# Performance work log

Hardware: AMD Instinct MI355X
Metric: run time of the kernel (lower is better)

The kernel has to match this reference:

```python
import math
import jax
import jax.numpy as jnp
from jax import lax
import numpy as np

D_MODEL = 2048
BATCH = 2
SEQ = 4096
DEPTH = 4
DEC_BATCH = 8
DEC_SEQ = 4096

N_MIXERS = 4
GRID_W = 64
PLE_DIM = 256
EPS = 1e-6
NEG_INF = -1e30

D_FF = 5632
FFN_CONV = 3

NA_HEADS = 16
NA_HEAD_DIM = D_MODEL // NA_HEADS
NA_WIN_R = 8
NA_WIN_C = 16

SG_CHUNK = 128
SG_WIDTH = D_MODEL
SG_GROUPS = 16
SG_GROUP_DIM = SG_WIDTH // SG_GROUPS

GDN_QK_HEADS = 16
GDN_V_HEADS = 32
GDN_DK = 128
GDN_DV = 128
GDN_CONV = 3
GDN_CHUNK = 64
GDN_QK_WIDTH = GDN_QK_HEADS * GDN_DK
GDN_V_WIDTH = GDN_V_HEADS * GDN_DV
GDN_CONV_WIDTH = 2 * GDN_QK_WIDTH + GDN_V_WIDTH
GDN_IN_WIDTH = GDN_CONV_WIDTH + GDN_V_WIDTH + 4 * GDN_V_HEADS

S5_GROUP_DIM = 16
S5_GROUPS = D_MODEL // S5_GROUP_DIM
S5_STATE = 64
S5_CHUNK = 128

N_NA = len(range(0, DEPTH, N_MIXERS))
N_SG = len(range(1, DEPTH, N_MIXERS))
N_GDN = len(range(2, DEPTH, N_MIXERS))
N_S5 = len(range(3, DEPTH, N_MIXERS))


def rmsnorm(x, g):
    xf = x.astype(jnp.float32)
    y = xf * lax.rsqrt(jnp.mean(xf * xf, axis=-1, keepdims=True) + EPS)
    return (y * g.astype(jnp.float32)).astype(x.dtype)


def l2norm(t):
    return t * lax.rsqrt(jnp.sum(t * t, axis=-1, keepdims=True) + EPS)


def dwconv_centred(x, w):
    width = w.shape[0]
    half = width // 2
    seq = x.shape[1]
    xp = jnp.pad(x, ((0, 0), (half, half), (0, 0)))
    return sum(xp[:, k:k + seq] * w[k] for k in range(width))


def neighbourhood_attention(h, w_qkv, w_o, rpb):
    bsz, seq, _ = h.shape
    rows = seq // GRID_W
    win_r = min(NA_WIN_R, rows)
    q, k, v = jnp.split(h @ w_qkv, 3, axis=-1)
    grid = lambda t: t.reshape(bsz, rows, GRID_W, NA_HEADS, NA_HEAD_DIM)
    q, k, v = grid(q) * NA_HEAD_DIM ** -0.5, grid(k), grid(v)
    row_start = np.clip(np.arange(rows) - win_r // 2, 0, rows - win_r)
    cols = np.arange(GRID_W)
    col_start = np.clip(cols - NA_WIN_C // 2, 0, GRID_W - NA_WIN_C)
    col_valid = (cols[None, :] >= col_start[:, None]) & (cols[None, :] < col_start[:, None] + NA_WIN_C)
    dc_idx = np.clip(cols[None, :] - cols[:, None] + NA_WIN_C - 1, 0, 2 * NA_WIN_C - 2)
    bias_c = jnp.where(col_valid, rpb[:, :, dc_idx].astype(jnp.float32), NEG_INF)
    bias_c = jnp.transpose(bias_c, (0, 2, 1, 3))
    dr_idx = row_start[:, None] + np.arange(win_r)[None, :] - np.arange(rows)[:, None] + NA_WIN_R - 1

    def one_row(args):
        q_r, r0, dri = args
        k_w = lax.dynamic_slice_in_dim(k, r0, win_r, axis=1)
        v_w = lax.dynamic_slice_in_dim(v, r0, win_r, axis=1)
        s = jnp.einsum('bqhd,bajhd->bhqaj', q_r, k_w, preferred_element_type=jnp.float32)
        s = s + jnp.take(bias_c, dri, axis=2)
        pr = jax.nn.softmax(s.reshape(bsz, NA_HEADS, GRID_W, win_r * GRID_W), axis=-1).reshape(s.shape)
        return jnp.einsum('bhqaj,bajhd->bqhd', pr.astype(v.dtype), v_w)

    out = lax.map(one_row, (jnp.moveaxis(q, 1, 0), jnp.asarray(row_start, jnp.int32), jnp.asarray(dr_idx, jnp.int32)))
    out = jnp.moveaxis(out, 0, 1).reshape(bsz, seq, D_MODEL)
    return out @ w_o


def spatial_gating(h, w_in, sg_norm, w_s, b_s, w_o):
    bsz, seq, _ = h.shape
    n = seq // SG_CHUNK
    u, v = jnp.split(jax.nn.gelu(h @ w_in), 2, axis=-1)
    v = rmsnorm(v, sg_norm).reshape(bsz, n, SG_CHUNK, SG_GROUPS, SG_GROUP_DIM)
    mixed = jnp.einsum('gts,bnsgc->bntgc', w_s, v) + b_s.T[:, :, None]
    return (u * mixed.reshape(bsz, seq, SG_WIDTH)) @ w_o


def gated_delta_scan(q, k, v, g, beta):
    bsz, seq = q.shape[:2]
    n = seq // GDN_CHUNK
    rep = GDN_V_HEADS // GDN_QK_HEADS
    tri_incl = np.tril(np.ones((GDN_CHUNK, GDN_CHUNK), bool))
    tri_strict = np.tril(np.ones((GDN_CHUNK, GDN_CHUNK), bool), -1)
    eye = jnp.eye(GDN_CHUNK, dtype=jnp.float32)

    def chunks(t):
        return jnp.moveaxis(t.reshape(bsz, n, GDN_CHUNK, *t.shape[2:]), 1, 0)

    def tr(t):
        return jnp.swapaxes(t, -1, -2)

    def step(state, inp):
        qc, kc, vc, gc, bc = inp
        qh = jnp.swapaxes(jnp.repeat(qc, rep, axis=2), 1, 2)
        kh = jnp.swapaxes(jnp.repeat(kc, rep, axis=2), 1, 2)
        vh = jnp.swapaxes(vc, 1, 2)
        gam = jnp.cumsum(jnp.swapaxes(gc, 1, 2), axis=-1)
        bet = jnp.swapaxes(bc, 1, 2)
        decay = jnp.exp(jnp.where(tri_incl, gam[..., :, None] - gam[..., None, :], -jnp.inf))
        m = jnp.where(tri_strict, (kh @ tr(kh)) * decay, 0.0) * bet[..., :, None]
        e_gam = jnp.exp(gam)
        rhs = jnp.concatenate([kh * (bet * e_gam)[..., None], vh * bet[..., None]], axis=-1)
        sol = lax.linalg.triangular_solve(eye + m, rhs, left_side=True, lower=True, unit_diagonal=True)
        w_mat, u_val = sol[..., :GDN_DK], sol[..., GDN_DK:]
        u = u_val - w_mat @ state
        o = (qh * e_gam[..., None]) @ state + ((qh @ tr(kh)) * decay) @ u
        k_dec = kh * jnp.exp(gam[..., -1:] - gam)[..., None]
        new_state = e_gam[..., -1][..., None, None] * state + tr(k_dec) @ u
        return new_state, o

    state0 = jnp.zeros((bsz, GDN_V_HEADS, GDN_DK, GDN_DV), jnp.float32)
    _, o = lax.scan(step, state0, (chunks(q), chunks(k), chunks(v), chunks(g), chunks(beta)))
    return jnp.transpose(o, (1, 0, 3, 2, 4)).reshape(bsz, seq, GDN_V_HEADS, GDN_DV)


def gated_deltanet(h, w_in, conv_w, a_log, dt_bias, out_norm, w_o):
    bsz, seq, _ = h.shape
    proj = h @ w_in
    qkv = jax.nn.silu(dwconv_centred(proj[..., :GDN_CONV_WIDTH], conv_w)).astype(jnp.float32)
    z = proj[..., GDN_CONV_WIDTH:GDN_CONV_WIDTH + GDN_V_WIDTH]
    ab = proj[..., GDN_CONV_WIDTH + GDN_V_WIDTH:].astype(jnp.float32).reshape(bsz, seq, 2, 2, GDN_V_HEADS)
    q = l2norm(qkv[..., :GDN_QK_WIDTH].reshape(bsz, seq, GDN_QK_HEADS, GDN_DK)) * GDN_DK ** -0.5
    k = l2norm(qkv[..., GDN_QK_WIDTH:2 * GDN_QK_WIDTH].reshape(bsz, seq, GDN_QK_HEADS, GDN_DK))
    v = qkv[..., 2 * GDN_QK_WIDTH:].reshape(bsz, seq, GDN_V_HEADS, GDN_DV)
    decay_rate = jnp.exp(a_log.astype(jnp.float32))
    g = -decay_rate * jax.nn.softplus(ab[:, :, :, 0] + dt_bias.astype(jnp.float32))
    beta = jax.nn.sigmoid(ab[:, :, :, 1])
    o_fwd = gated_delta_scan(q, k, v, g[:, :, 0], beta[:, :, 0])
    o_bwd = jnp.flip(gated_delta_scan(jnp.flip(q, 1), jnp.flip(k, 1), jnp.flip(v, 1),
                                      jnp.flip(g[:, :, 1], 1), jnp.flip(beta[:, :, 1], 1)), 1)
    zg = jax.nn.silu(z.astype(jnp.float32).reshape(bsz, seq, GDN_V_HEADS, GDN_DV))
    o = rmsnorm(o_fwd + o_bwd, out_norm) * zg
    return o.reshape(bsz, seq, GDN_V_WIDTH).astype(h.dtype) @ w_o


def s5_direction(u, a_re, a_im, log_dt, b_re, b_im, c_re, c_im):
    bsz, seq = u.shape[:2]
    n = seq // S5_CHUNK
    f32 = jnp.float32
    lam = lax.complex(a_re.astype(f32), a_im.astype(f32))
    dt = jnp.exp(log_dt.astype(f32))[:, None]
    a_bar = jnp.exp(lam * dt)
    b_bar = ((a_bar - 1.0) / lam)[..., None] * lax.complex(b_re.astype(f32), b_im.astype(f32))
    c = lax.complex(c_re.astype(f32), c_im.astype(f32))
    bu = jnp.einsum('gpc,bsgc->bsgp', b_bar, u.astype(jnp.complex64))
    bu = jnp.moveaxis(bu.reshape(bsz, n, S5_CHUNK, S5_GROUPS, S5_STATE), 1, 0)
    a_elems = jnp.broadcast_to(a_bar, (bsz, S5_CHUNK, S5_GROUPS, S5_STATE))
    powers = jnp.exp(lam[None] * dt[None] * jnp.arange(1, S5_CHUNK + 1, dtype=f32)[:, None, None])

    def binop(e1, e2):
        return (e2[0] * e1[0], e2[0] * e1[1] + e2[1])

    def step(x_prev, bu_c):
        _, xs = lax.associative_scan(binop, (a_elems, bu_c), axis=1)
        xs = xs + powers[None] * x_prev[:, None]
        y = jnp.einsum('gcp,blgp->blgc', c, xs).real
        return xs[:, -1], y

    x0 = jnp.zeros((bsz, S5_GROUPS, S5_STATE), jnp.complex64)
    _, ys = lax.scan(step, x0, bu)
    return jnp.moveaxis(ys, 0, 1).reshape(bsz, seq, S5_GROUPS, S5_GROUP_DIM)


def s5_mixer(h, a_re, a_im, log_dt, b_re, b_im, c_re, c_im, d_skip, w_glu):
    bsz, seq, _ = h.shape
    hf = h.astype(jnp.float32)
    u = hf.reshape(bsz, seq, S5_GROUPS, S5_GROUP_DIM)
    y_f = s5_direction(u, a_re[0], a_im[0], log_dt[0], b_re[0], b_im[0], c_re[0], c_im[0])
    y_b = jnp.flip(s5_direction(jnp.flip(u, 1), a_re[1], a_im[1], log_dt[1], b_re[1], b_im[1], c_re[1], c_im[1]), 1)
    y = (y_f + y_b).reshape(bsz, seq, D_MODEL) + d_skip * hf
    y = jax.nn.gelu(y).astype(h.dtype)
    a, b = jnp.split(y @ w_glu, 2, axis=-1)
    return a * jax.nn.sigmoid(b)


def conv_glu_ffn(h, w_gu, conv_w, conv_b, w_down):
    gate, up = jnp.split(h @ w_gu, 2, axis=-1)
    gate = dwconv_centred(gate, conv_w) + conv_b
    return (jax.nn.silu(gate) * up) @ w_down


def trunk(x, p, w):
    for i in range(DEPTH):
        kind, j = i % N_MIXERS, i // N_MIXERS
        h = rmsnorm(x, w['norm_mix'][i])
        if kind == 0:
            mix = neighbourhood_attention(h, w['na_w_qkv'][j], w['na_w_o'][j], w['na_rpb'][j])
        elif kind == 1:
            mix = spatial_gating(h, w['sg_w_in'][j], w['sg_norm'][j], w['sg_w_s'][j], w['sg_b_s'][j], w['sg_w_o'][j])
        elif kind == 2:
            mix = gated_deltanet(h, w['gdn_w_in'][j], w['gdn_conv_w'][j], w['gdn_a_log'][j], w['gdn_dt_bias'][j],
                                 w['gdn_out_norm'][j], w['gdn_w_o'][j])
        else:
            mix = s5_mixer(h, w['s5_a_re'][j], w['s5_a_im'][j], w['s5_log_dt'][j], w['s5_b_re'][j], w['s5_b_im'][j],
                           w['s5_c_re'][j], w['s5_c_im'][j], w['s5_d'][j], w['s5_w_glu'][j])
        x = x + mix
# ... rest of the reference not shown
```

## Files before the change

kernel.hip:

```cpp
#include <hip/hip_runtime.h>
#include <cstdio>
#include <cstdint>
#define XB_TMO      128
#define XB_XCNT(j)  (256  + 64 * (j))
#define XB_XSUB(j)  (1280 + 64 * (j))
#define XB_XGEN(j)  (2304 + 64 * (j))
#define XB_TOP      3328
#define XB_TOPGEN   3392
#define XCD_BAR_WORDS 3456
#define XB_SPIN_CAP (1u << 18)
#define LAS __attribute__((address_space(3)))

__device__ __forceinline__ unsigned xb_ld(unsigned* p)              { return __hip_atomic_load(p, __ATOMIC_RELAXED, __HIP_MEMORY_SCOPE_AGENT); }
__device__ __forceinline__ unsigned xb_add(unsigned* p, unsigned v) { return __hip_atomic_fetch_add(p, v, __ATOMIC_RELAXED, __HIP_MEMORY_SCOPE_AGENT); }
__device__ __forceinline__ unsigned xb_xcc_id() { return (unsigned)__builtin_amdgcn_s_getreg((3 << 11) | 20) & 0xFu; }
#define XB_SPIN(cond, bar) do { unsigned _sp = 0; while (cond) { __builtin_amdgcn_s_sleep(1); \
    if ((++_sp & 255u) == 0u) { if (xb_ld(&(bar)[XB_TMO])) break; if (_sp > XB_SPIN_CAP) { atomicAdd(&(bar)[XB_TMO], 1u); break; } } } } while (0)

struct XcdBarrier {
    unsigned* bar; unsigned x;
    volatile LAS unsigned* st;
};

__device__ __forceinline__ XcdBarrier xcd_barrier_post(unsigned* bar, volatile LAS unsigned* st) {
// ... 789 lines not shown
    for (int task = blockIdx.x * 8 + w; task < NSEQ * 128; task += gridDim.x * 8) {
        const int seq = task >> 7, gr = task & 127;
        for (int dir = 0; dir < 2; ++dir) {
            const int dg = dir * 128 + gr;
            const float are = a->in[22][dg * 64 + lane], aim = a->in[23][dg * 64 + lane], dt = expf(a->in[24][dg]);
            const float er = expf(are * dt); float sn, cs; sincosf(aim * dt, &sn, &cs);
            const float abr = er * cs, abi = er * sn;
            const float den = 1.0f / (are * are + aim * aim);
            const float cr = ((abr - 1.0f) * are + abi * aim) * den, ci = (abi * are - (abr - 1.0f) * aim) * den;
            float Br[16], Bi[16];
#pragma unroll
            for (int c = 0; c < 16; ++c) { const float bre = a->in[25][((size_t)dg * 64 + lane) * 16 + c], bim = a->in[26][((size_t)dg * 64 + lane) * 16 + c]; Br[c] = cr * bre - ci * bim; Bi[c] = cr * bim + ci * bre; }
            const int oc = lane & 15, tb = lane >> 4;
            float Cr[64], Ci[64];
#pragma unroll
            for (int p = 0; p < 64; ++p) { Cr[p] = a->in[27][((size_t)dg * 16 + oc) * 64 + p]; Ci[p] = a->in[28][((size_t)dg * 16 + oc) * 64 + p]; }
            const float dsk = a->in[29][gr * 16 + oc];
            float xr = 0.f, xi = 0.f;
            for (int blk = 0; blk < SEQ / 16; ++blk) {
                { const int tt = lane >> 2, c4 = (lane & 3) * 4, step = blk * 16 + tt, pos = dir ? SEQ - 1 - step : step; const size_t row = (size_t)seq * SEQ + pos;
                  const f32x4 xv = *(const f32x4*)(X + row * D + gr * 16 + c4); const f32x4 gm = *(const f32x4*)(gmix + gr * 16 + c4); const float rsd = rstd_of(rs[row]);
                  *(LAS f32x4*)(U + tt * 16 + c4) = xv * gm * rsd; }
                __builtin_amdgcn_wave_barrier();
                for (int tt = 0; tt < 16; ++tt) {
                    float bur = 0.f, bui = 0.f;
#pragma unroll
                    for (int c = 0; c < 16; c += 4) { const f32x4 u4 = *(const LAS f32x4*)(U + tt * 16 + c);
#pragma unroll
                        for (int e = 0; e < 4; ++e) { bur += Br[c + e] * u4[e]; bui += Bi[c + e] * u4[e]; } }
                    const float nr = abr * xr - abi * xi + bur, ni = abr * xi + abi * xr + bui; xr = nr; xi = ni;
                    XS[(tt * 64 + lane) * 2] = xr; XS[(tt * 64 + lane) * 2 + 1] = xi;
                }
                __builtin_amdgcn_wave_barrier();
                for (int i = 0; i < 4; ++i) {
                    const int t = tb * 4 + i; float y = 0.f;
#pragma unroll
                    for (int p = 0; p < 64; p += 2) { const f32x4 x2 = *(const LAS f32x4*)(XS + (t * 64 + p) * 2); y += Cr[p] * x2[0] - Ci[p] * x2[1] + Cr[p + 1] * x2[2] - Ci[p + 1] * x2[3]; }
                    const int step = blk * 16 + t, pos = dir ? SEQ - 1 - step : step; const size_t row = (size_t)seq * SEQ + pos;
                    if (dir == 0) YF[row * D + gr * 16 + oc] = y;
                    else { const float yt = y + YF[row * D + gr * 16 + oc] + dsk * U[t * 16 + oc]; Y[row * D + gr * 16 + oc] = f2bf(geluf_(yt)); }
                }
                __builtin_amdgcn_wave_barrier();
            }
        }
    }
}

__device__ __forceinline__ void final_norm(ArgsCP a, const rs_t* rs) {
    const int tid = tidx(), w = tid >> 6, lane = tid & 63; const float* g = a->in[7];
    for (int row = blockIdx.x * 8 + w; row < T; row += gridDim.x * 8) {
        const float s = rstd_of(rs[row]);
#pragma unroll
        for (int q = 0; q < 8; ++q) { const int c = (q * 64 + lane) * 4; f32x4 v = *(const f32x4*)(a->out + (size_t)row * D + c); const f32x4 gv = *(const f32x4*)(g + c); v = v * gv * s; *(f32x4*)(a->out + (size_t)row * D + c) = v; }
    }
}


namespace gdn {
typedef short s16x8 __attribute__((ext_vector_type(8)));
typedef short s16x4 __attribute__((ext_vector_type(4)));
constexpr int QS = 0, QPITCH = 272;
constexpr int KS = QS + 64 * QPITCH;
constexpr int VS = KS + 64 * QPITCH;
constexpr int WS_ = VS + 64 * QPITCH;
constexpr int KT = WS_ + 64 * QPITCH, KTPITCH = 144;
constexpr int MB = KT + 128 * KTPITCH, MPITCH = 144;
constexpr int A2 = MB + 64 * MPITCH;
constexpr int MD = A2 + 64 * MPITCH;
constexpr int DV = MD + 4 * 16 * 17 * 4, DVPITCH = 40;
constexpr int TB = DV + 4 * 16 * DVPITCH;
constexpr int LDS_END = TB + 5 * 256;
static_assert(LDS_END <= LDS_STAGE, "gdn lds");

__device__ __forceinline__ s16x8 mk8(unsigned a, unsigned b, unsigned c, unsigned d) { u32x4 v; v.x = a; v.y = b; v.z = c; v.w = d; return __builtin_bit_cast(s16x8, v); }
__device__ __forceinline__ s16x8 cat8(u32x2 lo, u32x2 hi) { return mk8(lo.x, lo.y, hi.x, hi.y); }
__device__ __forceinline__ s16x4 mk4(unsigned a, unsigned b) { u32x2 v; v.x = a; v.y = b; return __builtin_bit_cast(s16x4, v); }

__device__ __forceinline__ void scan(LAS unsigned char* lds, const bf16_t* QK, const bf16_t* VP, const float* GB, bf16_t* OF, bf16_t* OB, int nseq) {
    const int tid = tidx(), w = __builtin_amdgcn_readfirstlane(tid >> 6), lane = tid & 63;
#define GDN_FRESH() int ln_ = lane; asm volatile("" : "+v"(ln_)); const int g = ln_ >> 4, n = ln_ & 15;
    LAS float* gam = (LAS float*)(lds + TB); LAS float* eg = gam + 64; LAS float* bg = gam + 128; LAS float* bt = gam + 192; LAS float* dl = gam + 256;
    const int nunits = nseq * 64;
    for (int unit = blockIdx.x; unit < nunits; unit += gridDim.x) {
        const int seq = unit >> 6, h = (unit >> 1) & 31, dir = unit & 1, hq = h >> 1;
        bf16_t* OD = dir ? OB : OF;
        f32x4 S[8];
#pragma unroll
        for (int i = 0; i < 8; ++i) S[i] = (f32x4){0.f, 0.f, 0.f, 0.f};
        u32x4 pq[2], pk[2], pv[2]; float pg = 0.f, pb = 0.f;
#define GDN_LOADG(c) do { _Pragma("unroll") for (int i_ = 0; i_ < 2; ++i_) { const int p_ = tid + 512 * i_, ir_ = p_ >> 4, c16_ = (p_ & 15) * 8; \
            const int st_ = (c) * 64 + ir_, pos_ = dir ? SEQ - 1 - st_ : st_; const size_t row_ = (size_t)seq * SEQ + pos_; \
            pq[i_] = *(const u32x4*)(QK + row_ * 4096 + hq * 128 + c16_); pk[i_] = *(const u32x4*)(QK + row_ * 4096 + 2048 + hq * 128 + c16_); pv[i_] = *(const u32x4*)(VP + row_ * 4096 + h * 128 + c16_); } \
            if (tid < 64) { const int st_ = (c) * 64 + tid, pos_ = dir ? SEQ - 1 - st_ : st_; const size_t row_ = (size_t)seq * SEQ + pos_; pg = GB[row_ * 128 + dir * 64 + h]; pb = GB[row_ * 128 + dir * 64 + 32 + h]; } } while (0)
#define GDN_STORE() do { _Pragma("unroll") for (int i_ = 0; i_ < 2; ++i_) { const int p_ = tid + 512 * i_, ir_ = p_ >> 4, c16_ = (p_ & 15) * 8; \
            *(LAS u32x4*)(lds + QS + ir_ * QPITCH + c16_ * 2) = pq[i_]; *(LAS u32x4*)(lds + KS + ir_ * QPITCH + c16_ * 2) = pk[i_]; *(LAS u32x4*)(lds + VS + ir_ * QPITCH + c16_ * 2) = pv[i_]; \
            const unsigned kw_[4] = {pk[i_].x, pk[i_].y, pk[i_].z, pk[i_].w}; \
            _Pragma("unroll") for (int e_ = 0; e_ < 4; ++e_) { *(LAS bf16_t*)(lds + KT + (c16_ + 2 * e_) * KTPITCH + ir_ * 2) = (bf16_t)(kw_[e_] & 0xffffu); *(LAS bf16_t*)(lds + KT + (c16_ + 2 * e_ + 1) * KTPITCH + ir_ * 2) = (bf16_t)(kw_[e_] >> 16); } } \
            if (tid < 64) { float gs_ = pg; _Pragma("unroll") for (int o_ = 1; o_ < 64; o_ <<= 1) { const float t_ = __shfl_up(gs_, o_); if (lane >= o_) gs_ += t_; } \
                const float gl_ = __shfl(gs_, 63), e_ = __expf(gs_); gam[tid] = gs_; eg[tid] = e_; bg[tid] = pb * e_; bt[tid] = pb; dl[tid] = __expf(gl_ - gs_); } } while (0)
        GDN_LOADG(0);
        __syncthreads();
        GDN_STORE();
        __syncthreads();
        for (int c = 0; c < 64; ++c) {
            { GDN_FRESH() const int rb = w & 3, cbp = w >> 2;
#pragma unroll
              for (int cc = 0; cc < 2; ++cc) { const int cb = cbp * 2 + cc;
                  f32x4 a1 = (f32x4){0.f, 0.f, 0.f, 0.f}, a2 = a1;
#pragma unroll
                  for (int ks = 0; ks < 4; ++ks) {
                      const s16x8 ak = *(const LAS s16x8*)(lds + KS + (16 * rb + n) * QPITCH + (32 * ks + 8 * g) * 2);
                      const s16x8 aq = *(const LAS s16x8*)(lds + QS + (16 * rb + n) * QPITCH + (32 * ks + 8 * g) * 2);
                      const s16x8 bk = *(const LAS s16x8*)(lds + KS + (16 * cb + n) * QPITCH + (32 * ks + 8 * g) * 2);
                      a1 = __builtin_amdgcn_mfma_f32_16x16x32_bf16(ak, bk, a1, 0, 0, 0);
                      a2 = __builtin_amdgcn_mfma_f32_16x16x32_bf16(aq, bk, a2, 0, 0, 0); }
                  const int j = 16 * cb + n; const float gj = gam[j];
#pragma unroll
                  for (int e = 0; e < 4; ++e) { const int i = 16 * rb + 4 * g + e; const float d = __expf(fminf(gam[i] - gj, 0.f));
                      const float mm = (j < i) ? a1[e] * d * bt[i] : 0.f, am = (j <= i) ? a2[e] * d : 0.f;
                      *(LAS bf16_t*)(lds + MB + i * MPITCH + j * 2) = f2bf(mm); *(LAS bf16_t*)(lds + A2 + i * MPITCH + j * 2) = f2bf(am);
                      if (cb == rb) *(LAS float*)(lds + MD + ((rb * 16 + 4 * g + e) * 17 + n) * 4) = mm; } } }
            __syncthreads();
            if (w < 4) { GDN_FRESH() const LAS float* N = (const LAS float*)(lds + MD + w * 16 * 17 * 4); float y[16];
#pragma unroll
                for (int j = 15; j >= 0; --j) { float s = (j == n) ? 1.f : 0.f;
#pragma unroll
                    for (int i = j + 1; i < 16; ++i) s -= y[i] * N[i * 17 + j];
                    y[j] = s; }
                float y4[4];
#pragma unroll
                for (int e = 0; e < 4; ++e) { float v = y[0];
#pragma unroll
                    for (int q = 1; q < 16; ++q) v = (4 * g + e == q) ? y[q] : v;
                    y4[e] = v; }
                u32x2 dv; dv.x = pk2(y4[0], y4[1]); dv.y = pk2(y4[2], y4[3]);
                *(LAS u32x2*)(lds + DV + (w * 16 + n) * DVPITCH + 4 * g * 2) = dv; }
            __syncthreads();
            f32x4 xw[4], u[4];
            { GDN_FRESH()
#pragma unroll
            for (int b = 0; b < 4; ++b) {
                f32x4 aw, au;
#pragma unroll
                for (int e = 0; e < 4; ++e) { const int i = 16 * b + 4 * g + e;
                    aw[e] = bf2f(*(const LAS bf16_t*)(lds + KS + i * QPITCH + (16 * w + n) * 2)) * bg[i];
                    au[e] = bf2f(*(const LAS bf16_t*)(lds + VS + i * QPITCH + (16 * w + n) * 2)) * bt[i]; }
#pragma unroll
                for (int j = 0; j < 4; ++j) if (j < b) {
                    const s16x4 am = *(const LAS s16x4*)(lds + MB + (16 * b + n) * MPITCH + (16 * j + 4 * g) * 2);
                    const s16x4 bw = mk4(pk2(xw[j][0], xw[j][1]) ^ 0x80008000u, pk2(xw[j][2], xw[j][3]) ^ 0x80008000u);
                    const s16x4 bu = mk4(pk2(u[j][0], u[j][1]) ^ 0x80008000u, pk2(u[j][2], u[j][3]) ^ 0x80008000u);
                    aw = __builtin_amdgcn_mfma_f32_16x16x16bf16_1k(am, bw, aw, 0, 0, 0);
                    au = __builtin_amdgcn_mfma_f32_16x16x16bf16_1k(am, bu, au, 0, 0, 0); }
                const s16x4 ad = *(const LAS s16x4*)(lds + DV + (b * 16 + n) * DVPITCH + 4 * g * 2);
                xw[b] = __builtin_amdgcn_mfma_f32_16x16x16bf16_1k(ad, mk4(pk2(aw[0], aw[1]), pk2(aw[2], aw[3])), (f32x4){0.f, 0.f, 0.f, 0.f}, 0, 0, 0);
                u[b]  = __builtin_amdgcn_mfma_f32_16x16x16bf16_1k(ad, mk4(pk2(au[0], au[1]), pk2(au[2], au[3])), (f32x4){0.f, 0.f, 0.f, 0.f}, 0, 0, 0);
#pragma unroll
                for (int e = 0; e < 4; ++e) *(LAS bf16_t*)(lds + WS_ + (16 * b + 4 * g + e) * QPITCH + (16 * w + n) * 2) = f2bf(xw[b][e]);
                __builtin_amdgcn_sched_barrier(0);
            } }
            __syncthreads();
            if (c + 1 < 64) GDN_LOADG(c + 1);
            s16x8 Sb[4];
#pragma unroll
            for (int ks = 0; ks < 4; ++ks) Sb[ks] = mk8(pk2(S[2 * ks][0], S[2 * ks][1]), pk2(S[2 * ks][2], S[2 * ks][3]), pk2(S[2 * ks + 1][0], S[2 * ks + 1][1]), pk2(S[2 * ks + 1][2], S[2 * ks + 1][3]));
            { GDN_FRESH()
#pragma unroll
            for (int rb = 0; rb < 4; ++rb) {
#pragma unroll
                for (int ks = 0; ks < 4; ++ks) {
                    const LAS unsigned char* wp = lds + WS_ + (16 * rb + n) * QPITCH + (32 * ks + 4 * g) * 2;
                    const s16x8 aw = cat8(*(const LAS u32x2*)wp, *(const LAS u32x2*)(wp + 32));
                    const u32x4 sv = __builtin_bit_cast(u32x4, Sb[ks]);
                    const s16x8 sneg = mk8(sv.x ^ 0x80008000u, sv.y ^ 0x80008000u, sv.z ^ 0x80008000u, sv.w ^ 0x80008000u);
                    u[rb] = __builtin_amdgcn_mfma_f32_16x16x32_bf16(aw, sneg, u[rb], 0, 0, 0); }
                __builtin_amdgcn_sched_barrier(0); } }
            s16x8 Ub[2], Ud[2];
            { GDN_FRESH()
#pragma unroll
            for (int ks = 0; ks < 2; ++ks) {
                Ub[ks] = mk8(pk2(u[2 * ks][0], u[2 * ks][1]), pk2(u[2 * ks][2], u[2 * ks][3]), pk2(u[2 * ks + 1][0], u[2 * ks + 1][1]), pk2(u[2 * ks + 1][2], u[2 * ks + 1][3]));
                const f32x4 d0 = *(const LAS f32x4*)(dl + 32 * ks + 4 * g), d1 = *(const LAS f32x4*)(dl + 32 * ks + 16 + 4 * g);
                Ud[ks] = mk8(pk2(u[2 * ks][0] * d0[0], u[2 * ks][1] * d0[1]), pk2(u[2 * ks][2] * d0[2], u[2 * ks][3] * d0[3]),
                             pk2(u[2 * ks + 1][0] * d1[0], u[2 * ks + 1][1] * d1[1]), pk2(u[2 * ks + 1][2] * d1[2], u[2 * ks + 1][3] * d1[3])); } }
            { GDN_FRESH()
#pragma unroll
            for (int rb = 0; rb < 4; ++rb) { f32x4 oa = (f32x4){0.f, 0.f, 0.f, 0.f}, o2 = oa;
#pragma unroll
                for (int ks = 0; ks < 4; ++ks) { const LAS unsigned char* qp = lds + QS + (16 * rb + n) * QPITCH + (32 * ks + 4 * g) * 2;
                    o2 = __builtin_amdgcn_mfma_f32_16x16x32_bf16(cat8(*(const LAS u32x2*)qp, *(const LAS u32x2*)(qp + 32)), Sb[ks], o2, 0, 0, 0); }
#pragma unroll
                for (int ks = 0; ks < 2; ++ks) { const LAS unsigned char* ap = lds + A2 + (16 * rb + n) * MPITCH + (32 * ks + 4 * g) * 2;
                    oa = __builtin_amdgcn_mfma_f32_16x16x32_bf16(cat8(*(const LAS u32x2*)ap, *(const LAS u32x2*)(ap + 32)), Ub[ks], oa, 0, 0, 0); }
#pragma unroll
                for (int e = 0; e < 4; ++e) { const int i = 16 * rb + 4 * g + e, st = c * 64 + i, pos = dir ? SEQ - 1 - st : st;
                    OD[((size_t)seq * SEQ + pos) * 4096 + h * 128 + 16 * w + n] = f2bf(eg[i] * o2[e] + oa[e]); }
                __builtin_amdgcn_sched_barrier(0); } }
            { GDN_FRESH() const float egl = eg[63];
#pragma unroll
              for (int sb = 0; sb < 8; ++sb) { f32x4 acc = S[sb] * egl;
#pragma unroll
                  for (int ks = 0; ks < 2; ++ks) { const LAS unsigned char* kp = lds + KT + (16 * sb + n) * KTPITCH + (32 * ks + 4 * g) * 2;
                      acc = __builtin_amdgcn_mfma_f32_16x16x32_bf16(cat8(*(const LAS u32x2*)kp, *(const LAS u32x2*)(kp + 32)), Ud[ks], acc, 0, 0, 0); }
                  S[sb] = acc; __builtin_amdgcn_sched_barrier(0); } }
            __syncthreads();
            if (c + 1 < 64) GDN_STORE();
            __syncthreads();
        }
#undef GDN_LOADG
#undef GDN_STORE
#undef GDN_FRESH
    }
}
}

namespace na {
typedef short s16x8 __attribute__((ext_vector_type(8)));
constexpr int VPITCH = 288;
constexpr int VRING = 0, RPB = 512 * VPITCH;
constexpr int LDS_END = RPB + 15 * 31 * 4 + 4;
__device__ __forceinline__ s16x8 mk8(unsigned a, unsigned b, unsigned c, unsigned d) { u32x4 v; v.x = a; v.y = b; v.z = c; v.w = d; return __builtin_bit_cast(s16x8, v); }

__device__ __forceinline__ void attention(ArgsCP a, LAS unsigned char* lds, const bf16_t* QKV, bf16_t* AO) {
    const int tid = tidx(), w = __builtin_amdgcn_readfirstlane(tid >> 6), lane = tid & 63, g = lane >> 4, n = lane & 15;
    const int j = w & 3, hh = w >> 2;
    const int c0 = min(max(16 * j - 8, 0), 32), qcol = 16 * j + n, cs = min(max(qcol - 8, 0), 48);
    LAS float* rpbs = (LAS float*)(lds + RPB);
    const int nitems = NSEQ * 16 * 64, G = gridDim.x;
    const int per = (nitems + G - 1) / G, it0 = blockIdx.x * per, it1 = min(nitems, it0 + per);
    int cur_sh = -1, have_lo = 0, have_hi = 0;
    const unsigned vbase = (unsigned)(size_t)(lds + VRING);
    for (int it = it0; it < it1; ++it) {
        const int sh = it >> 6, r = it & 63, seq = sh >> 4, h = sh & 15, r0 = min(max(r - 4, 0), 56);
        const size_t tbase = (size_t)seq * SEQ;
        __syncthreads();
        if (sh != cur_sh) { cur_sh = sh; have_lo = have_hi = 0; for (int i = tid; i < 15 * 31; i += NTHR) rpbs[i] = a->in[10][h * 465 + i]; }
        { int lo = r0, hi = r0 + 8; if (have_hi > lo && have_lo <= lo) lo = have_hi;
          for (int kr = lo; kr < hi; ++kr) {
#pragma unroll
              for (int i = 0; i < 2; ++i) { const int p = tid + 512 * i, col = p >> 4, c16 = (p & 15) * 8;
                  const u32x4 v = *(const u32x4*)(QKV + (tbase + kr * 64 + col) * 6144 + 4096 + h * 128 + c16);
                  *(LAS u32x4*)(lds + VRING + ((kr & 7) * 64 + col) * VPITCH + c16 * 2) = v; } }
          have_lo = r0; have_hi = r0 + 8; }
        s16x8 qf[4];
        { const bf16_t* qp = QKV + (tbase + r * 64 + qcol) * 6144 + h * 128 + 8 * g;
#pragma unroll
          for (int ks = 0; ks < 4; ++ks) qf[ks] = *(const s16x8*)(qp + 32 * ks); }
        f32x4 sacc[16];
        const bf16_t* kp0 = QKV + (tbase + r0 * 64 + c0 + n) * 6144 + 2048 + h * 128 + 8 * g;
#pragma unroll
        for (int kb = 0; kb < 16; ++kb) {
            const bf16_t* kp = kp0 + (size_t)((kb >> 1) * 64 + (kb & 1) * 16) * 6144;
            s16x8 kf[4];
#pragma unroll
            for (int ks = 0; ks < 4; ++ks) kf[ks] = *(const s16x8*)(kp + 32 * ks);
            f32x4 acc = (f32x4){0.f, 0.f, 0.f, 0.f};
#pragma unroll
            for (int ks = 0; ks < 4; ++ks) acc = __builtin_amdgcn_mfma_f32_16x16x32_bf16(kf[ks], qf[ks], acc, 0, 0, 0);
            sacc[kb] = acc;
        }
        __syncthreads();
        float mx = -1e30f;
#pragma unroll
        for (int kb = 0; kb < 16; ++kb) { const int aw = kb >> 1, dr = r0 + aw - r + 7;
#pragma unroll
            for (int e = 0; e < 4; ++e) { const int kc = c0 + 16 * (kb & 1) + 4 * g + e; const bool valid = (kc >= cs) && (kc < cs + 16);
                const int dc = min(max(kc - qcol + 15, 0), 30);
                const float s = valid ? sacc[kb][e] + rpbs[dr * 31 + dc] : -1e30f; sacc[kb][e] = s; mx = fmaxf(mx, s); } }
        mx = fmaxf(mx, __shfl_xor(mx, 16)); mx = fmaxf(mx, __shfl_xor(mx, 32));
        float sum = 0.f;
#pragma unroll
        for (int kb = 0; kb < 16; ++kb)
#pragma unroll
            for (int e = 0; e < 4; ++e) { const float p = __expf(sacc[kb][e] - mx); sacc[kb][e] = p; sum += p; }
        sum += __shfl_xor(sum, 16); sum += __shfl_xor(sum, 32);
        const float inv = 1.0f / sum;
        s16x8 pb[8];
#pragma unroll
        for (int kp = 0; kp < 8; ++kp) pb[kp] = mk8(pk2(sacc[2 * kp][0], sacc[2 * kp][1]), pk2(sacc[2 * kp][2], sacc[2 * kp][3]), pk2(sacc[2 * kp + 1][0], sacc[2 * kp + 1][1]), pk2(sacc[2 * kp + 1][2], sacc[2 * kp + 1][3]));
#pragma unroll
        for (int ci = 0; ci < 4; ++ci) { const int c = 4 * hh + ci;
            u32x2 vt[16];
            { const unsigned lanepart = (unsigned)((4 * g + (n >> 2)) * VPITCH + (16 * c + 4 * (n & 3)) * 2);
              unsigned ad[8];
#pragma unroll
              for (int kp = 0; kp < 8; ++kp) ad[kp] = vbase + (unsigned)((((r0 + kp) & 7) * 64 + c0) * VPITCH) + lanepart;
              asm volatile("ds_read_b64_tr_b16 %0, %16\n\tds_read_b64_tr_b16 %1, %16 offset:4608\n\tds_read_b64_tr_b16 %2, %17\n\tds_read_b64_tr_b16 %3, %17 offset:4608\n\t"
                           "ds_read_b64_tr_b16 %4, %18\n\tds_read_b64_tr_b16 %5, %18 offset:4608\n\tds_read_b64_tr_b16 %6, %19\n\tds_read_b64_tr_b16 %7, %19 offset:4608\n\t"
                           "ds_read_b64_tr_b16 %8, %20\n\tds_read_b64_tr_b16 %9, %20 offset:4608\n\tds_read_b64_tr_b16 %10, %21\n\tds_read_b64_tr_b16 %11, %21 offset:4608\n\t"
                           "ds_read_b64_tr_b16 %12, %22\n\tds_read_b64_tr_b16 %13, %22 offset:4608\n\tds_read_b64_tr_b16 %14, %23\n\tds_read_b64_tr_b16 %15, %23 offset:4608\n\t"
                           "s_waitcnt lgkmcnt(0)"
                           : "=&v"(vt[0]), "=&v"(vt[1]), "=&v"(vt[2]), "=&v"(vt[3]), "=&v"(vt[4]), "=&v"(vt[5]), "=&v"(vt[6]), "=&v"(vt[7]),
                             "=&v"(vt[8]), "=&v"(vt[9]), "=&v"(vt[10]), "=&v"(vt[11]), "=&v"(vt[12]), "=&v"(vt[13]), "=&v"(vt[14]), "=&v"(vt[15])
                           : "v"(ad[0]), "v"(ad[1]), "v"(ad[2]), "v"(ad[3]), "v"(ad[4]), "v"(ad[5]), "v"(ad[6]), "v"(ad[7]) : "memory"); }
            f32x4 oacc = (f32x4){0.f, 0.f, 0.f, 0.f};
#pragma unroll
            for (int kp = 0; kp < 8; ++kp) oacc = __builtin_amdgcn_mfma_f32_16x16x32_bf16(mk8(vt[2 * kp].x, vt[2 * kp].y, vt[2 * kp + 1].x, vt[2 * kp + 1].y), pb[kp], oacc, 0, 0, 0);
            u32x2 ov; ov.x = pk2(oacc[0] * inv, oacc[1] * inv); ov.y = pk2(oacc[2] * inv, oacc[3] * inv);
            *(u32x2*)(AO + (tbase + r * 64 + qcol) * D + h * 128 + 16 * c + 4 * g) = ov;
        }
    }
}
}
#ifndef MK_SINGLE
#define MK_SINGLE 1
#endif
constexpr int NPH = 38;

__global__ void __launch_bounds__(NTHR, 2) mk_fwd(Args a_unused) {
    extern __shared__ __attribute__((aligned(16))) unsigned char lds_raw[];
    LAS unsigned char* lds = (LAS unsigned char*)lds_raw;
    int ph_lo, ph_hi;
    XcdBarrier bar;
    { ArgsCP a0 = argp(); ph_lo = a0->ph_lo; ph_hi = a0->ph_hi;
      bar.bar = (unsigned*)(a0->ws + WS_CTL); bar.x = 0; bar.st = (volatile LAS unsigned*)(lds + LDS_BAR);
      if (ph_hi - ph_lo > 1) {
          if (threadIdx.x < 4) ((LAS unsigned*)(lds + LDS_BAR))[threadIdx.x] = 0u;
          __syncthreads();
          bar = xcd_barrier_post((unsigned*)(a0->ws + WS_CTL), (volatile LAS unsigned*)(lds + LDS_BAR));
      } }
    int ph = 0;
#define PH_BEGIN if (ph >= ph_lo && ph < ph_hi) { ArgsCP a = argp(); unsigned char* ws = a->ws; float* X = a->out; rs_t* RS = (rs_t*)(ws + WS_RS); \
        bf16_t* XB0 = (bf16_t*)(ws + WS_XB0); bf16_t* XB1 = (bf16_t*)(ws + WS_XB1); unsigned char* BIG = ws + WS_BIG; (void)X; (void)RS; (void)XB0; (void)XB1; (void)BIG;
#define PH_END   } if (ph >= ph_lo && ph + 1 < ph_hi) xcd_barrier(bar); ++ph;
#define RSB(k) (RS + (size_t)(k) * T)

    PH_BEGIN prologue(a, lds); PH_END

#define FFN_PLE(L, XBc, XBo) \
    PH_BEGIN { EpiFfn E{(bf16_t*)(BIG + BIG_HID2), (bf16_t*)(BIG + BIG_EDGE), RSB(3 * (L) + 1), a->in[32] + (size_t)(L) * 3 * DFF, a->in[33] + (size_t)(L) * DFF}; \
               run_gemm(lds, XBc, (const bf16_t*)(ws + WS_WGU + (L) * SZ_WGU), T, 2 * DFF, D, E); } PH_END \
    PH_BEGIN { ffn_fixup(a, (L), (const bf16_t*)(BIG + BIG_EDGE), (bf16_t*)(BIG + BIG_HID2)); \
               EpiScale E{XBo, D, nullptr, nullptr, -1}; \
               run_gemm(lds, (const bf16_t*)(ws + WS_PB) + (size_t)(L) * T * PLED, (const bf16_t*)(ws + WS_WPP + (L) * SZ_WPP), T, D, PLED, E); } PH_END \
    PH_BEGIN { EpiResid E{X, XBc, RSB(3 * (L) + 2)}; \
               run_gemm(lds, (const bf16_t*)(BIG + BIG_HID2), (const bf16_t*)(ws + WS_WDN + (L) * SZ_WDN), T, D, DFF, E); } PH_END \
    PH_BEGIN { EpiPle E{X, XBo, RSB(3 * (L) + 3), RSB(3 * (L) + 2), XBo}; \
               run_gemm(lds, XBc, (const bf16_t*)(ws + WS_WPG + (L) * SZ_WPG), T, D, D, E); } PH_END

    PH_BEGIN { EpiScale E{(bf16_t*)BIG, 6144, RSB(0), nullptr, -1}; run_gemm(lds, XB0, (const bf16_t*)(ws + WS_NAQ), T, 6144, D, E); } PH_END
    PH_BEGIN na::attention(a, lds, (const bf16_t*)BIG, XB1); PH_END
    PH_BEGIN { EpiResid E{X, XB0, RSB(1)}; run_gemm(lds, XB1, (const bf16_t*)(ws + WS_NAO), T, D, D, E); } PH_END
    FFN_PLE(0, XB0, XB1)
    PH_BEGIN { EpiGelu E{(bf16_t*)BIG, 4096, RSB(3), RSB(13), 8}; run_gemm(lds, XB1, (const bf16_t*)(ws + WS_SGI), T, 4096, D, E); } PH_END
    PH_BEGIN sgu_mix(a, lds, (const bf16_t*)BIG, RSB(13), XB0); PH_END
    PH_BEGIN { EpiResid E{X, XB1, RSB(4)}; run_gemm(lds, XB0, (const bf16_t*)(ws + WS_SGO), T, D, D, E); } PH_END
    FFN_PLE(1, XB1, XB0)
#pragma unroll 1
    for (int gg = 0; gg < NGG; ++gg) {
        const size_t r0 = (size_t)gg * GG_ROWS;
#define GDN_PTRS bf16_t* PROJ = (bf16_t*)(BIG + BIG_PROJ); bf16_t* OF = PROJ; bf16_t* OB = (bf16_t*)(BIG + BIG_OB); bf16_t* VP = (bf16_t*)(BIG + BIG_VP); \
        float* AB = (float*)(BIG + BIG_AB); float* GB = (float*)(BIG + BIG_GB); bf16_t* QK = XB1; (void)PROJ; (void)OF; (void)OB; (void)VP; (void)AB; (void)GB; (void)QK;
        PH_BEGIN { GDN_PTRS EpiScale E{PROJ, 8192, RSB(6) + r0, AB, 32}; run_gemm(lds, XB0 + r0 * D, (const bf16_t*)(ws + WS_GDI), GG_ROWS, GDI_N1, D, E); } PH_END
        PH_BEGIN { GDN_PTRS gdn_conv(a, PROJ, AB, QK, VP, GB, GG_ROWS); } PH_END
        PH_BEGIN { GDN_PTRS gdn::scan(lds, QK, VP, GB, OF, OB, GG_ROWS / SEQ); } PH_END
        PH_BEGIN { GDN_PTRS gdn_sumnorm(a, OF, OB, GG_ROWS); } PH_END
        PH_BEGIN { GDN_PTRS EpiGdnZ E{OF, 4096, RSB(6) + r0}; run_gemm(lds, XB0 + r0 * D, (const bf16_t*)(ws + WS_GDI) + (size_t)GDI_N1 * D, GG_ROWS, 4096, D, E); } PH_END
        PH_BEGIN { GDN_PTRS EpiResid E{X + r0 * D, XB0 + r0 * D, RSB(7) + r0}; run_gemm(lds, OF, (const bf16_t*)(ws + WS_GDO), GG_ROWS, D, 4096, E); } PH_END
    }
    FFN_PLE(2, XB0, XB1)
    PH_BEGIN s5_scan(a, lds, X, RSB(9), (float*)BIG, XB0); PH_END
    PH_BEGIN { EpiGlu E{X, XB1, RSB(10)}; run_gemm(lds, XB0, (const bf16_t*)(ws + WS_S5G), T, 4096, D, E); } PH_END
    FFN_PLE(3, XB1, XB0)
    PH_BEGIN final_norm(a, RSB(12)); PH_END
}
}

extern "C" void kernel_launch(void* const* d_in, const int* in_sizes, int n_in, void* d_out, int out_size, void* d_ws, size_t ws_size, hipStream_t stream) {
    using namespace mk;
    static int grid = 0;
    if (grid == 0) {
        if (n_in != 37 || out_size != T * D || ws_size < WS_END) { fprintf(stderr, "kernel_launch: unexpected problem (n_in %d, out %d, ws %zu < %zu)\n", n_in, out_size, ws_size, (size_t)WS_END); grid = -1; return; }
        int dev = 0, cus = 0;
        if (hipGetDevice(&dev) != hipSuccess || hipDeviceGetAttribute(&cus, hipDeviceAttributeMultiprocessorCount, dev) != hipSuccess) { grid = -1; return; }
        if (hipFuncSetAttribute((const void*)mk_fwd, hipFuncAttributeMaxDynamicSharedMemorySize, LDS_BYTES) != hipSuccess) { fprintf(stderr, "kernel_launch: hipFuncSetAttribute failed\n"); grid = -1; return; }
        int per_cu = 0;
        if (hipOccupancyMaxActiveBlocksPerMultiprocessor(&per_cu, (const void*)mk_fwd, NTHR, LDS_BYTES) != hipSuccess || per_cu < 1) fprintf(stderr, "kernel_launch: occupancy query says %d\n", per_cu);
        (void)hipGetLastError();
        grid = cus > 0 ? cus : 256;
    }
    if (grid < 0) return;
    (void)hipMemsetAsync(d_ws, 0, ZERO_BYTES, stream);
    Args a{};
    for (int i = 0; i < 37; ++i) a.in[i] = (const float*)d_in[i];
    a.out = (float*)d_out; a.ws = (unsigned char*)d_ws;
#if MK_SINGLE
    a.ph_lo = 0; a.ph_hi = NPH;
    hipLaunchKernelGGL(mk_fwd, dim3(grid), dim3(NTHR), LDS_BYTES, stream, a);
#else
    for (int p = 0; p < NPH; ++p) { a.ph_lo = p; a.ph_hi = p + 1; hipLaunchKernelGGL(mk_fwd, dim3(grid), dim3(NTHR), LDS_BYTES, stream, a); }
#endif
}
```

Baseline: 25.20 ms.

## Rewrite S5 scan phase to use MFMA for B/C projections with blocked scan

Replaces the S5 scan phase with a new per-wave implementation. The input projection B·u and the output projection C·x now run as bf16 MFMA operations over 16-timestep blocks. The complex recurrence inside each block is computed with a two-level scan: sequential over 4 elements, then lane shuffles using precomputed powers A^4, A^8 and A^(4g). The state is transposed through LDS with ds_read_b64_tr_b16 to feed the C-projection MFMA. This aims to cut the scalar FMA work of the old scan, at the cost of bf16 rounding of B, C and the states.

```diff
diff --git a/kernel.hip b/kernel.hip
--- a/kernel.hip
+++ b/kernel.hip
@@ -1115,6 +1115,95 @@
     }
 }
 }
+
+namespace s5 {
+typedef short s16x8 __attribute__((ext_vector_type(8)));
+typedef short s16x4 __attribute__((ext_vector_type(4)));
+constexpr int XPITCH = 40, WAVE_LDS = 128 * XPITCH;
+__device__ __forceinline__ void cpow(float are_dt, float aim_dt, float k, float& pr, float& pi) { const float e = expf(are_dt * k); float s, c; sincosf(aim_dt * k, &s, &c); pr = e * c; pi = e * s; }
+
+__device__ __forceinline__ void scan(ArgsCP a, LAS unsigned char* lds, const float* X, const rs_t* rs, float* YF, bf16_t* Y) {
+    const int tid = tidx(), w = __builtin_amdgcn_readfirstlane(tid >> 6), lane = tid & 63, g = lane >> 4, n = lane & 15;
+    LAS unsigned char* xl = lds + w * WAVE_LDS;
+    const unsigned xbase = (unsigned)(size_t)xl;
+    const float* gmix = a->in[4] + 3 * D;
+    for (int task = blockIdx.x * 8 + w; task < NSEQ * 128; task += gridDim.x * 8) {
+        const int seq = task >> 7, gr = task & 127;
+        const f32x4 gm4 = *(const f32x4*)(gmix + gr * 16 + 4 * g);
+        const float gmn = gmix[gr * 16 + n], dsk = a->in[29][gr * 16 + n];
+        for (int dir = 0; dir < 2; ++dir) {
+            const int dg = dir * 128 + gr;
+            const float dt = expf(a->in[24][dg]);
+            float a1r[4], a1i[4], a4r[4], a4i[4], a8r[4], a8i[4], agr[4], agi[4];
+            s16x4 bfr[8]; s16x8 cfr[4];
+#pragma unroll
+            for (int pb = 0; pb < 4; ++pb) { const int p = 16 * pb + n;
+                const float are = a->in[22][dg * 64 + p], aim = a->in[23][dg * 64 + p], ad = are * dt, ai = aim * dt;
+                cpow(ad, ai, 1.f, a1r[pb], a1i[pb]); cpow(ad, ai, 4.f, a4r[pb], a4i[pb]);
+                cpow(ad, ai, 8.f, a8r[pb], a8i[pb]); cpow(ad, ai, (float)(4 * g), agr[pb], agi[pb]);
+                const float den = 1.0f / (are * are + aim * aim);
+                const float cr = ((a1r[pb] - 1.0f) * are + a1i[pb] * aim) * den, ci = (a1i[pb] * are - (a1r[pb] - 1.0f) * aim) * den;
+                const f32x4 bre = *(const f32x4*)(a->in[25] + ((size_t)dg * 64 + p) * 16 + 4 * g), bim = *(const f32x4*)(a->in[26] + ((size_t)dg * 64 + p) * 16 + 4 * g);
+                float br[4], bi[4];
+#pragma unroll
+                for (int e = 0; e < 4; ++e) { br[e] = cr * bre[e] - ci * bim[e]; bi[e] = cr * bim[e] + ci * bre[e]; }
+                u32x2 t0; t0.x = pk2(br[0], br[1]); t0.y = pk2(br[2], br[3]); bfr[pb] = __builtin_bit_cast(s16x4, t0);
+                u32x2 t1; t1.x = pk2(bi[0], bi[1]); t1.y = pk2(bi[2], bi[3]); bfr[4 + pb] = __builtin_bit_cast(s16x4, t1); }
+#pragma unroll
+            for (int ks = 0; ks < 4; ++ks) { const int p0 = 32 * ks + 8 * g; const bool im = p0 >= 64;
+                const float* src = (im ? a->in[28] : a->in[27]) + ((size_t)dg * 16 + n) * 64 + (p0 & 63);
+                const f32x4 c0 = *(const f32x4*)src, c1 = *(const f32x4*)(src + 4); const float sg = im ? -1.f : 1.f;
+                u32x4 t; t.x = pk2(c0[0] * sg, c0[1] * sg); t.y = pk2(c0[2] * sg, c0[3] * sg); t.z = pk2(c1[0] * sg, c1[1] * sg); t.w = pk2(c1[2] * sg, c1[3] * sg);
+                cfr[ks] = __builtin_bit_cast(s16x8, t); }
+            float xpr[4], xpi[4];
+#pragma unroll
+            for (int pb = 0; pb < 4; ++pb) { xpr[pb] = 0.f; xpi[pb] = 0.f; }
+            f32x4 un; rs_t rn;
+            { const int pos = dir ? SEQ - 1 - n : n; const size_t row = (size_t)seq * SEQ + pos; un = *(const f32x4*)(X + row * D + gr * 16 + 4 * g); rn = rs[row]; }
+            for (int blk = 0; blk < SEQ / 16; ++blk) {
+                const f32x4 uc = un; const float rsd = rstd_of(rn);
+                if (blk + 1 < SEQ / 16) { const int st = (blk + 1) * 16 + n, pos = dir ? SEQ - 1 - st : st; const size_t row = (size_t)seq * SEQ + pos; un = *(const f32x4*)(X + row * D + gr * 16 + 4 * g); rn = rs[row]; }
+                u32x2 uf; uf.x = pk2(uc[0] * gm4[0] * rsd, uc[1] * gm4[1] * rsd); uf.y = pk2(uc[2] * gm4[2] * rsd, uc[3] * gm4[3] * rsd);
+                const s16x4 ua = __builtin_bit_cast(s16x4, uf);
+                f32x4 bu[8];
+#pragma unroll
+                for (int q = 0; q < 8; ++q) bu[q] = __builtin_amdgcn_mfma_f32_16x16x16bf16_1k(ua, bfr[q], (f32x4){0.f, 0.f, 0.f, 0.f}, 0, 0, 0);
+#pragma unroll
+                for (int pb = 0; pb < 4; ++pb) {
+                    float Lr = bu[pb][0], Li = bu[4 + pb][0];
+#pragma unroll
+                    for (int e = 1; e < 4; ++e) { const float tr = a1r[pb] * Lr - a1i[pb] * Li + bu[pb][e], ti = a1r[pb] * Li + a1i[pb] * Lr + bu[4 + pb][e]; Lr = tr; Li = ti; }
+                    { const float tr = __shfl(Lr, lane - 16), ti = __shfl(Li, lane - 16); if (g >= 1) { Lr += a4r[pb] * tr - a4i[pb] * ti; Li += a4r[pb] * ti + a4i[pb] * tr; } }
+                    { const float tr = __shfl(Lr, lane - 32), ti = __shfl(Li, lane - 32); if (g >= 2) { Lr += a8r[pb] * tr - a8i[pb] * ti; Li += a8r[pb] * ti + a8i[pb] * tr; } }
+                    float cr = agr[pb] * xpr[pb] - agi[pb] * xpi[pb], ci = agr[pb] * xpi[pb] + agi[pb] * xpr[pb];
+                    { const float tr = __shfl(Lr, lane - 16), ti = __shfl(Li, lane - 16); if (g >= 1) { cr += tr; ci += ti; } }
+                    float xr[4], xi[4];
+#pragma unroll
+                    for (int e = 0; e < 4; ++e) { const float pr = e ? xr[e - 1] : cr, pi = e ? xi[e - 1] : ci; xr[e] = a1r[pb] * pr - a1i[pb] * pi + bu[pb][e]; xi[e] = a1r[pb] * pi + a1i[pb] * pr + bu[4 + pb][e]; }
+                    xpr[pb] = __shfl(xr[3], 48 + n); xpi[pb] = __shfl(xi[3], 48 + n);
+                    u32x2 wr_; wr_.x = pk2(xr[0], xr[1]); wr_.y = pk2(xr[2], xr[3]); *(LAS u32x2*)(xl + (16 * pb + n) * XPITCH + 8 * g) = wr_;
+                    u32x2 wi_; wi_.x = pk2(xi[0], xi[1]); wi_.y = pk2(xi[2], xi[3]); *(LAS u32x2*)(xl + (64 + 16 * pb + n) * XPITCH + 8 * g) = wi_;
+                    __builtin_amdgcn_sched_barrier(0);
+                }
+                u32x2 xt[8];
+                { const unsigned ad = xbase + (unsigned)((8 * g + (n >> 2)) * XPITCH + 8 * (n & 3));
+                  asm volatile("s_waitcnt lgkmcnt(0)\n\tds_read_b64_tr_b16 %0, %8\n\tds_read_b64_tr_b16 %1, %8 offset:160\n\tds_read_b64_tr_b16 %2, %8 offset:1280\n\tds_read_b64_tr_b16 %3, %8 offset:1440\n\t"
+                               "ds_read_b64_tr_b16 %4, %8 offset:2560\n\tds_read_b64_tr_b16 %5, %8 offset:2720\n\tds_read_b64_tr_b16 %6, %8 offset:3840\n\tds_read_b64_tr_b16 %7, %8 offset:4000\n\t"
+                               "s_waitcnt lgkmcnt(0)"
+                               : "=&v"(xt[0]), "=&v"(xt[1]), "=&v"(xt[2]), "=&v"(xt[3]), "=&v"(xt[4]), "=&v"(xt[5]), "=&v"(xt[6]), "=&v"(xt[7]) : "v"(ad) : "memory"); }
+                f32x4 y = (f32x4){0.f, 0.f, 0.f, 0.f};
+#pragma unroll
+                for (int ks = 0; ks < 4; ++ks) { u32x4 t; t.x = xt[2 * ks].x; t.y = xt[2 * ks].y; t.z = xt[2 * ks + 1].x; t.w = xt[2 * ks + 1].y;
+                    y = __builtin_amdgcn_mfma_f32_16x16x32_bf16(__builtin_bit_cast(s16x8, t), cfr[ks], y, 0, 0, 0); }
+#pragma unroll
+                for (int e = 0; e < 4; ++e) { const int st = blk * 16 + 4 * g + e, pos = dir ? SEQ - 1 - st : st; const size_t row = (size_t)seq * SEQ + pos;
+                    if (dir == 0) YF[row * D + gr * 16 + n] = y[e];
+                    else { const float hv = X[row * D + gr * 16 + n] * rstd_of(rs[row]) * gmn; Y[row * D + gr * 16 + n] = f2bf(geluf_(y[e] + YF[row * D + gr * 16 + n] + dsk * hv)); } }
+            }
+        }
+    }
+}
+}
 #ifndef MK_SINGLE
 #define MK_SINGLE 1
 #endif
@@ -1172,7 +1261,7 @@
         PH_BEGIN { GDN_PTRS EpiResid E{X + r0 * D, XB0 + r0 * D, RSB(7) + r0}; run_gemm(lds, OF, (const bf16_t*)(ws + WS_GDO), GG_ROWS, D, 4096, E); } PH_END
     }
     FFN_PLE(2, XB0, XB1)
-    PH_BEGIN s5_scan(a, lds, X, RSB(9), (float*)BIG, XB0); PH_END
+    PH_BEGIN s5::scan(a, lds, X, RSB(9), (float*)BIG, XB0); PH_END
     PH_BEGIN { EpiGlu E{X, XB1, RSB(10)}; run_gemm(lds, XB0, (const bf16_t*)(ws + WS_S5G), T, 4096, D, E); } PH_END
     FFN_PLE(3, XB1, XB0)
     PH_BEGIN final_norm(a, RSB(12)); PH_END
```

New measurement: 23.28 ms. 1.08x faster.
